# Optimization experiments

Hardware: AMD Instinct MI355X
Metric: run time of the kernel (lower is better)

The kernel has to match this reference:

```python
import math
import jax, jax.numpy as jnp
from jax import lax

D_MODEL = 1024
BATCH = 4
SEQ = 8192
DEPTH = 2

GRID_W = 64
CTX_LEN = 256
N_BRANCH = 4
BRANCH_WIDTH = 256
POOL_WIDTH = 256
POOL_GROUPS = 4
POOL_GROUP_DIM = POOL_WIDTH // POOL_GROUPS
POOL_WINDOWS = (2, 4, 8, 16)
NA_HEADS = 4
NA_HEAD_DIM = 64
NA_WIDTH = NA_HEADS * NA_HEAD_DIM
NA_ROWS = 8
NA_COLS = 16
DIFF_HEADS = 4
DIFF_HEAD_DIM = 32
DIFF_QK_WIDTH = DIFF_HEADS * 2 * DIFF_HEAD_DIM
DIFF_V_WIDTH = DIFF_HEADS * 2 * DIFF_HEAD_DIM
MLA_HEADS = 4
MLA_NOPE_DIM = 64
MLA_ROPE_DIM = 32
MLA_V_DIM = 64
MLA_Q_RANK = 256
MLA_KV_RANK = 128
FFN_HIDDEN = 2816
N_ADA = 9
ROPE_BASE = 10000.0
Q_BLOCK = 128
NORM_EPS = 1e-6
NEG_INF = -1e30
MIX_SPLITS = (POOL_WIDTH, NA_WIDTH, NA_WIDTH, NA_WIDTH, DIFF_QK_WIDTH, DIFF_QK_WIDTH, DIFF_V_WIDTH, MLA_Q_RANK, MLA_KV_RANK, MLA_ROPE_DIM, N_BRANCH * D_MODEL)
MIX_IN_WIDTH = sum(MIX_SPLITS)


def rmsnorm(x, g):
    xf = x.astype(jnp.float32)
    y = xf * lax.rsqrt(jnp.mean(xf * xf, axis=-1, keepdims=True) + NORM_EPS)
    return (y * g.astype(jnp.float32)).astype(x.dtype)


def modulate(xn, shift, scale):
    return xn * (1 + scale) + shift


def swiglu(x, w_in, w_out):
    a, b = jnp.split(x @ w_in, 2, axis=-1)
    return (jax.nn.silu(a) * b) @ w_out


def split_heads(t, h):
    b, n, _ = t.shape
    return t.reshape(b, n, h, -1).transpose(0, 2, 1, 3)


def merge_heads(t):
    b, h, n, d = t.shape
    return t.transpose(0, 2, 1, 3).reshape(b, n, h * d)


def split_mix(proj):
    points, acc = [], 0
    for w in MIX_SPLITS[:-1]:
        acc += w
        points.append(acc)
    return jnp.split(proj, points, axis=-1)


def rope_tables(n, rot_dim):
    t = jnp.arange(n, dtype=jnp.int32)
    pos = jnp.stack([t // GRID_W, t % GRID_W], axis=0).astype(jnp.float32)
    half = rot_dim // 2
    inv = ROPE_BASE ** (-jnp.arange(0, half, 2, dtype=jnp.float32) / half)
    ang = pos[:, :, None] * inv
    return jnp.cos(ang), jnp.sin(ang)


def apply_axial_rope(x, cos, sin):
    half = x.shape[-1] // 2
    quarter = half // 2
    outs = []
    for a in range(2):
        xa = x[..., a * half:(a + 1) * half].astype(jnp.float32)
        x1, x2 = xa[..., :quarter], xa[..., quarter:]
        outs.append(x1 * cos[a] - x2 * sin[a])
        outs.append(x1 * sin[a] + x2 * cos[a])
    return jnp.concatenate(outs, axis=-1).astype(x.dtype)


def sweep_query_blocks(fn, q, axis):
    n = q.shape[axis]
    nb = n // Q_BLOCK
    qb = q.reshape(q.shape[:axis] + (nb, Q_BLOCK) + q.shape[axis + 1:])
    qb = jnp.moveaxis(qb, axis, 0)
    out = lax.map(fn, qb)
    out = jnp.moveaxis(out, 0, 2)
    return out.reshape(out.shape[:2] + (n, out.shape[-1]))


def softmax_attend(q, k, v, scale):
    s = jnp.einsum('bhqd,bhkd->bhqk', q, k).astype(jnp.float32) * scale
    p = jax.nn.softmax(s, axis=-1).astype(v.dtype)
    return jnp.einsum('bhqk,bhkd->bhqd', p, v)


def centred_mean_minus_self(u, w):
    n = u.shape[1]
    cs = jnp.cumsum(u.astype(jnp.float32), axis=1)
    cs = jnp.pad(cs, ((0, 0), (1, 0), (0, 0)))
    i = jnp.arange(n)
    lo = jnp.clip(i - w // 2, 0, n)
    hi = jnp.clip(i - w // 2 + w, 0, n)
    cnt = (hi - lo).astype(jnp.float32)
    mean = (cs[:, hi] - cs[:, lo]) / cnt[None, :, None]
    return mean.astype(u.dtype) - u


def pool_mixer(u, w_grp, scale):
    b, n, _ = u.shape
    ug = u.reshape(b, n, POOL_GROUPS, POOL_GROUP_DIM)
    pooled = jnp.stack([centred_mean_minus_self(ug[:, :, g], w) for g, w in enumerate(POOL_WINDOWS)], axis=2)
    y = jnp.einsum('bngc,gce->bnge', pooled, w_grp).reshape(b, n, POOL_WIDTH)
    return y * scale


def neighbourhood_attention(q, k, v, kc, vc, rpb):
    b, h, n, dh = q.shape
    rows = n // GRID_W
    kr = min(NA_ROWS, rows)
    scale = dh ** -0.5
    r = jnp.arange(rows)
    key_rows = jnp.clip(r - kr // 2, 0, rows - kr)[:, None] + jnp.arange(kr)[None, :]
    j = jnp.arange(GRID_W)
    col_start = jnp.clip(j - NA_COLS // 2, 0, GRID_W - NA_COLS)
    col_ok = (j[None, :] >= col_start[:, None]) & (j[None, :] < col_start[:, None] + NA_COLS)
    dr = key_rows - r[:, None]
    dc = jnp.clip(j[None, :] - j[:, None] + NA_COLS - 1, 0, 2 * NA_COLS - 2)
    bias = jnp.take(rpb[:, dr + NA_ROWS - 1], dc, axis=-1).astype(jnp.float32)
    bias = jnp.where(col_ok, bias, NEG_INF).transpose(0, 1, 3, 2, 4)
    qg = q.reshape(b, h, rows, GRID_W, dh)
    kg = k.reshape(b, h, rows, GRID_W, dh)[:, :, key_rows]
    vg = v.reshape(b, h, rows, GRID_W, dh)[:, :, key_rows]
    s_loc = jnp.einsum('bhrqd,bhrikd->bhrqik', qg, kg).astype(jnp.float32) * scale + bias[None]
    s_ctx = jnp.einsum('bhrqd,bhld->bhrql', qg, kc).astype(jnp.float32) * scale
    n_loc = kr * GRID_W
    s = jnp.concatenate([s_loc.reshape(b, h, rows, GRID_W, n_loc), s_ctx], axis=-1)
    p = jax.nn.softmax(s, axis=-1).astype(v.dtype)
    p_loc = p[..., :n_loc].reshape(b, h, rows, GRID_W, kr, GRID_W)
    out = jnp.einsum('bhrqik,bhrikd->bhrqd', p_loc, vg) + jnp.einsum('bhrql,bhld->bhrqd', p[..., n_loc:], vc)
    return out.reshape(b, h, n, dh)


def diff_heads(t):
    b, n, _ = t.shape
    return t.reshape(b, n, DIFF_HEADS, 2, DIFF_HEAD_DIM).transpose(0, 2, 3, 1, 4)


def diff_attend(q, k, v, lam):
    s = jnp.einsum('bhcqd,bhckd->bhcqk', q, k).astype(jnp.float32) * DIFF_HEAD_DIM ** -0.5
    p = jax.nn.softmax(s, axis=-1)
    w = (p[:, :, 0] - lam * p[:, :, 1]).astype(v.dtype)
    return jnp.einsum('bhqk,bhke->bhqe', w, v)


def mla_project(qa, kva, kr, lp, rope):
    q = split_heads(rmsnorm(qa, lp['mla_q_norm_g']) @ lp['mla_w_qb'], MLA_HEADS)
    kv = split_heads(rmsnorm(kva, lp['mla_kv_norm_g']) @ lp['mla_w_kvb'], MLA_HEADS)
    q_nope, q_rope = q[..., :MLA_NOPE_DIM], q[..., MLA_NOPE_DIM:]
    k_nope, v = kv[..., :MLA_NOPE_DIM], kv[..., MLA_NOPE_DIM:]
    kr = kr[:, None]
    if rope is not None:
        q_rope = apply_axial_rope(q_rope, *rope)
        kr = apply_axial_rope(kr, *rope)
    q = jnp.concatenate([q_nope, q_rope], axis=-1)
    k = jnp.concatenate([k_nope, jnp.broadcast_to(kr, k_nope.shape[:-1] + (MLA_ROPE_DIM,))], axis=-1)
    return q, k, v


def merge_branches(ys, gate, w_branch, w_out):
    b, n, _ = gate.shape
    g = jax.nn.sigmoid(gate).reshape(b, n, N_BRANCH, D_MODEL)
    merged = g[:, :, 0] * (ys[0] @ w_branch[0])
    for i in range(1, N_BRANCH):
        merged = merged + g[:, :, i] * (ys[i] @ w_branch[i])
    return merged @ w_out


def token_mixing(u, uc, lp, lam_init, rope_diff, rope_mla, ctx_out):
    (a_pool, a_nq, a_nk, a_nv, a_dq, a_dk, a_dv, a_mq, a_mkv, a_mkr, a_gate) = split_mix(u @ lp['mix_w_in'])
    (c_pool, c_nq, c_nk, c_nv, c_dq, c_dk, c_dv, c_mq, c_mkv, c_mkr, c_gate) = split_mix(uc @ lp['mix_w_in'])
    y_pool = pool_mixer(a_pool, lp['pool_w'], lp['pool_scale'])
    nk_c, nv_c = split_heads(c_nk, NA_HEADS), split_heads(c_nv, NA_HEADS)
    y_na = merge_heads(neighbourhood_attention(split_heads(a_nq, NA_HEADS), split_heads(a_nk, NA_HEADS), split_heads(a_nv, NA_HEADS), nk_c, nv_c, lp['na_rpb']))
    dl = lp['diff_lambda'].astype(jnp.float32)
    lam = jnp.exp(jnp.sum(dl[0] * dl[1])) - jnp.exp(jnp.sum(dl[2] * dl[3])) + lam_init
    dq = apply_axial_rope(diff_heads(a_dq), *rope_diff)
    dk = apply_axial_rope(diff_heads(a_dk), *rope_diff)
    dv = split_heads(a_dv, DIFF_HEADS)
    dq_c, dk_c, dv_c = diff_heads(c_dq), diff_heads(c_dk), split_heads(c_dv, DIFF_HEADS)
    dk_all = jnp.concatenate([dk, dk_c], axis=3)
    dv_all = jnp.concatenate([dv, dv_c], axis=2)
    d_out = sweep_query_blocks(lambda qb: diff_attend(qb, dk_all, dv_all, lam), dq, axis=3)
    def diff_post(o):
        return merge_heads(rmsnorm(o, lp['diff_subln_g']) * (1.0 - lam_init))
    y_diff = diff_post(d_out)
    mla_scale = (MLA_NOPE_DIM + MLA_ROPE_DIM) ** -0.5
    mq, mk, mv = mla_project(a_mq, a_mkv, a_mkr, lp, rope_mla)
    mq_c, mk_c, mv_c = mla_project(c_mq, c_mkv, c_mkr, lp, None)
    mk_all = jnp.concatenate([mk, mk_c], axis=2)
    mv_all = jnp.concatenate([mv, mv_c], axis=2)
    y_mla = merge_heads(sweep_query_blocks(lambda qb: softmax_attend(qb, mk_all, mv_all, mla_scale), mq, axis=2))
    y = merge_branches([y_pool, y_na, y_diff, y_mla], a_gate, lp['branch_w_out'], lp['mix_w_out'])
    if not ctx_out:
        return y, None
    yc_pool = pool_mixer(c_pool, lp['pool_w'], lp['pool_scale'])
    yc_na = merge_heads(softmax_attend(split_heads(c_nq, NA_HEADS), nk_c, nv_c, NA_HEAD_DIM ** -0.5))
    yc_diff = diff_post(diff_attend(dq_c, dk_c, dv_c, lam))
    yc_mla = merge_heads(softmax_attend(mq_c, mk_c, mv_c, mla_scale))
    yc = merge_branches([yc_pool, yc_na, yc_diff, yc_mla], c_gate, lp['branch_w_out'], lp['mix_w_out'])
    return y, yc


def trunk_layer(h, hc, ada_lat, ada_ctx, lp, lam_init, rope_diff, rope_mla, ctx_out):
    m = jnp.split(ada_lat[:, None, :], N_ADA, axis=-1)
    mc = jnp.split(ada_ctx[None, :], N_ADA, axis=-1)

    def ffn_update(t, mod, sub, ffn_idx):
        tn = modulate(rmsnorm(t, lp['norm_g'][sub]), mod[3 * sub], mod[3 * sub + 1])
        return t + 0.5 * mod[3 * sub + 2] * swiglu(tn, lp['ffn_w_in'][ffn_idx], lp['ffn_w_out'][ffn_idx])

    h = ffn_update(h, m, 0, 0)
    hc = ffn_update(hc, mc, 0, 0)
    u = modulate(rmsnorm(h, lp['norm_g'][1]), m[3], m[4])
    uc = modulate(rmsnorm(hc, lp['norm_g'][1]), mc[3], mc[4])
    y, yc = token_mixing(u, uc, lp, lam_init, rope_diff, rope_mla, ctx_out)
    h = h + m[5] * y
    h = ffn_update(h, m, 2, 1)
    if ctx_out:
        hc = hc + mc[5] * yc
        hc = ffn_update(hc, mc, 2, 1)
    return h, hc


def setup_inputs(seed: int = 0) -> dict:
    key = jax.random.key(seed)
# ... rest of the reference not shown
```

## Files before the change

### kernel.hip

```cpp
#include <hip/hip_runtime.h>
#include <hip/hip_cooperative_groups.h>
#include <cstdio>
namespace cg = cooperative_groups;

#define LAS __attribute__((address_space(3)))
typedef unsigned short bf16_t;
typedef short bf16x8 __attribute__((ext_vector_type(8)));
typedef short s16x4 __attribute__((ext_vector_type(4)));
typedef float f32x4 __attribute__((ext_vector_type(4)));
typedef float f32x16 __attribute__((ext_vector_type(16)));
typedef unsigned u32x4 __attribute__((ext_vector_type(4)));
typedef unsigned u32x2 __attribute__((ext_vector_type(2)));

#ifndef PROBE_MASK
#define PROBE_MASK 0
#endif
#ifndef N_LAUNCH_MODE
#define N_LAUNCH_MODE 1
#endif

constexpr int RL = 32768, RA = 33792, FH = 2816;
constexpr int PJW = 2304;
constexpr int C_NQ = 256, C_NK = 512, C_NV = 768, C_DQ = 1024, C_DK = 1280, C_DV = 1536, C_MQ = 1792, C_MKV = 2048, C_MKR = 2176;
constexpr float LOG2E = 1.4426950408889634f;
// ... 135 lines not shown
#define PG8_STAGE(bufoff, gbase, voff) do { _Pragma("unroll") for (int _i = 0; _i < 2; ++_i) \
        __builtin_amdgcn_global_load_lds((const unsigned*)((const char*)(gbase) + (voff)[_i]), (LAS unsigned*)(lds + (bufoff) + ldsw + _i * 8192), 16, 0, 0); } while (0)
#define PG8_LDA(dst, b, h) do { _Pragma("unroll") for (int m = 0; m < 4; ++m) _Pragma("unroll") for (int k = 0; k < 2; ++k) dst[m][k] = *(const LAS bf16x8*)(lds + PG8_SA(b, h) + aoff + m * 2048 + k * 1024); } while (0)
#define PG8_LDB(dst, b, h) do { _Pragma("unroll") for (int n = 0; n < 2; ++n) _Pragma("unroll") for (int k = 0; k < 2; ++k) dst[n][k] = *(const LAS bf16x8*)(lds + PG8_SB(b, h) + boff + n * 2048 + k * 1024); } while (0)
#define PG8_MMA(ai, bj, At, Bt) do { __builtin_amdgcn_s_setprio(1); _Pragma("unroll") for (int m = 0; m < 4; ++m) _Pragma("unroll") for (int n = 0; n < 2; ++n) _Pragma("unroll") for (int k = 0; k < 2; ++k) \
        acc[ai][bj][m][n] = __builtin_amdgcn_mfma_f32_16x16x32_bf16(Bt[n][k], At[m][k], acc[ai][bj][m][n], 0, 0, 0); __builtin_amdgcn_s_setprio(0); } while (0)
#define PG8_WAIT_V(n) asm volatile("s_waitcnt vmcnt(" #n ")" ::: "memory")
#define PG8_WAIT_L(n) asm volatile("s_waitcnt lgkmcnt(" #n ")" ::: "memory")
#define PG8_BAR __builtin_amdgcn_s_barrier()
#define PG8_SCHED __builtin_amdgcn_sched_barrier(0)
    Unit cur, nxt; int ui = 0;
    if (!S.next(0, cur)) return;
    f32x4 acc[2][2][4][2];
#pragma unroll
    for (int a = 0; a < 2; ++a)
#pragma unroll
        for (int b = 0; b < 2; ++b)
#pragma unroll
            for (int m = 0; m < 4; ++m)
#pragma unroll
                for (int n = 0; n < 2; ++n) acc[a][b][m][n] = (f32x4){0.f, 0.f, 0.f, 0.f};
    bf16x8 At[4][2], B0[2][2], B1[2][2];
    const char* cA = (const char*)g.A + (size_t)cur.pm * tstepA; const char* cB = (const char*)g.Bt + (size_t)cur.pn * tstepB;
    PG8_STAGE(PG8_SB(0, 0), cB, voffB); PG8_STAGE(PG8_SA(0, 0), cA, voffA); PG8_STAGE(PG8_SB(0, 1), cB + hstepB, voffB); PG8_STAGE(PG8_SA(0, 1), cA + hstepA, voffA);
    if (wr == 1) PG8_BAR;
    PG8_WAIT_V(4); PG8_BAR;
    PG8_STAGE(PG8_SB(1, 0), cB + kstep, voffB); PG8_STAGE(PG8_SA(1, 0), cA + kstep, voffA); PG8_STAGE(PG8_SB(1, 1), cB + hstepB + kstep, voffB);
    PG8_WAIT_V(6); PG8_BAR;
    for (;;) {
        const bool has_next = S.next(ui + 1, nxt);
        const char* nA = has_next ? (const char*)g.A + (size_t)nxt.pm * tstepA : cA; const char* nB = has_next ? (const char*)g.Bt + (size_t)nxt.pn * tstepB : cB;
        for (int t = 0; t < nt; t += 2) {
            const bool last = (t == nt - 2);
            const char* a1 = cA + (size_t)(t + 1) * kstep;
            const char* a2 = last ? nA : cA + (size_t)(t + 2) * kstep; const char* b2 = last ? nB : cB + (size_t)(t + 2) * kstep;
            const char* a3 = a2 + kstep; const char* b3 = b2 + kstep;
            PG8_LDB(B0, 0, 0); PG8_SCHED; PG8_LDA(At, 0, 0); PG8_STAGE(PG8_SA(1, 1), a1 + hstepA, voffA);
            PG8_WAIT_L(8); PG8_BAR; PG8_WAIT_L(0); PG8_MMA(0, 0, At, B0); PG8_BAR; PG8_SCHED;
            PG8_LDB(B1, 0, 1); PG8_STAGE(PG8_SB(0, 0), b2, voffB);
            PG8_BAR; PG8_WAIT_L(0); PG8_MMA(0, 1, At, B1); PG8_BAR;
            PG8_LDA(At, 0, 1); PG8_STAGE(PG8_SA(0, 0), a2, voffA);
            PG8_BAR; PG8_WAIT_L(0); PG8_MMA(1, 0, At, B0); PG8_BAR; PG8_SCHED;
            PG8_STAGE(PG8_SB(0, 1), b2 + hstepB, voffB);
            PG8_WAIT_V(6); PG8_BAR; PG8_MMA(1, 1, At, B1); PG8_BAR;
            PG8_LDB(B0, 1, 0); PG8_SCHED; PG8_LDA(At, 1, 0); PG8_STAGE(PG8_SA(0, 1), a2 + hstepA, voffA);
            PG8_WAIT_L(8); PG8_BAR; PG8_WAIT_L(0); PG8_MMA(0, 0, At, B0); PG8_BAR; PG8_SCHED;
            PG8_LDB(B1, 1, 1); PG8_STAGE(PG8_SB(1, 0), b3, voffB);
            PG8_BAR; PG8_WAIT_L(0); PG8_MMA(0, 1, At, B1); PG8_BAR;
            PG8_LDA(At, 1, 1); PG8_STAGE(PG8_SA(1, 0), a3, voffA);
            PG8_BAR; PG8_WAIT_L(0); PG8_MMA(1, 0, At, B0); PG8_BAR; PG8_SCHED;
            PG8_STAGE(PG8_SB(1, 1), b3 + hstepB, voffB);
            PG8_WAIT_V(6); PG8_BAR; PG8_MMA(1, 1, At, B1); PG8_BAR;
            if constexpr (Epi::HOOK) { if ((((t + 2) & 3) == 0) && !last) E.hook(acc, cur, (t + 2) >> 2, wr, wc, fr, fq); }
        }
        E(acc, cur, wr, wc, fr, fq);
        if (!has_next) break;
#pragma unroll
        for (int a = 0; a < 2; ++a)
#pragma unroll
            for (int b = 0; b < 2; ++b)
#pragma unroll
                for (int m = 0; m < 4; ++m)
#pragma unroll
                    for (int n = 0; n < 2; ++n) acc[a][b][m][n] = (f32x4){0.f, 0.f, 0.f, 0.f};
        cur = nxt; cA = nA; cB = nB; ++ui;
    }
    PG8_WAIT_V(0);
    if (wr == 0) PG8_BAR;
    PG8_BAR;
#undef PG8_SA
#undef PG8_SB
#undef PG8_STAGE
#undef PG8_LDA
#undef PG8_LDB
#undef PG8_MMA
#undef PG8_WAIT_V
#undef PG8_WAIT_L
#undef PG8_BAR
#undef PG8_SCHED
}
}
using pg8::Unit;

struct EpiSwiglu {
    static constexpr bool HOOK = false;
    static constexpr bool PERM = true;
    bf16_t* HID;
    __device__ __forceinline__ void operator()(const f32x4 (&acc)[2][2][4][2], const Unit& u, int wr, int wc, int fr, int fq) const {
        const int row0 = u.pm * 256 + wr * 64 + fr, col0 = u.pn * 128 + wc * 32 + 8 * fq;
#pragma unroll
        for (int ai = 0; ai < 2; ++ai)
#pragma unroll
            for (int m = 0; m < 4; ++m) {
                const int row = row0 + ai * 128 + m * 16;
                float hv[8];
#pragma unroll
                for (int n = 0; n < 2; ++n)
#pragma unroll
                    for (int j = 0; j < 4; ++j) { const float a = acc[ai][0][m][n][j], b = acc[ai][1][m][n][j]; hv[4 * n + j] = a * sigmoidf_(a) * b; }
                u32x4 w; w.x = cvt_pk_bf16(hv[0], hv[1]); w.y = cvt_pk_bf16(hv[2], hv[3]); w.z = cvt_pk_bf16(hv[4], hv[5]); w.w = cvt_pk_bf16(hv[6], hv[7]);
                *(u32x4*)(HID + (size_t)row * FH + col0) = w;
            }
    }
};
struct EpiResid {
    static constexpr bool HOOK = false;
    static constexpr bool PERM = false;
    float* Hl; float* Hc; const float* gate; float coef;
    __device__ __forceinline__ void operator()(const f32x4 (&acc)[2][2][4][2], const Unit& u, int wr, int wc, int fr, int fq) const {
        const int row0 = u.pm * 256 + wr * 64 + fr, col0 = u.pn * 256 + wc * 32 + 4 * fq;
#pragma unroll
        for (int ai = 0; ai < 2; ++ai)
#pragma unroll
            for (int m = 0; m < 4; ++m) {
                const int row = row0 + ai * 128 + m * 16;
                float* hp = row < RL ? Hl + (size_t)row * 1024 : Hc + (size_t)(row - RL) * 1024;
                const float* gp = gate + (row < RL ? (row >> 13) : 4) * 9216;
#pragma unroll
                for (int bj = 0; bj < 2; ++bj)
#pragma unroll
                    for (int n = 0; n < 2; ++n) {
                        const int c = col0 + bj * 128 + n * 16;
                        const f32x4 g4 = *(const f32x4*)(gp + c); f32x4 h4 = *(const f32x4*)(hp + c);
                        h4 += (g4 * coef) * acc[ai][bj][m][n];
                        *(f32x4*)(hp + c) = h4;
                    }
            }
    }
};
struct EpiPJ {
    static constexpr bool HOOK = false;
    static constexpr bool PERM = true;
    bf16_t* PJ; unsigned char* G8;
    __device__ __forceinline__ void operator()(const f32x4 (&acc)[2][2][4][2], const Unit& u, int wr, int wc, int fr, int fq) const {
        const int row0 = u.pm * 256 + wr * 64 + fr, c0 = wc * 32 + 8 * fq;
        if (u.pn < 9) {
#pragma unroll
            for (int ai = 0; ai < 2; ++ai)
#pragma unroll
                for (int m = 0; m < 4; ++m) {
                    const int row = row0 + ai * 128 + m * 16;
#pragma unroll
                    for (int bj = 0; bj < 2; ++bj) {
                        const f32x4 v0 = acc[ai][bj][m][0], v1 = acc[ai][bj][m][1];
                        u32x4 w; w.x = cvt_pk_bf16(v0[0], v0[1]); w.y = cvt_pk_bf16(v0[2], v0[3]); w.z = cvt_pk_bf16(v1[0], v1[1]); w.w = cvt_pk_bf16(v1[2], v1[3]);
                        *(u32x4*)(PJ + (size_t)row * PJW + u.pn * 256 + bj * 128 + c0) = w;
                    }
                }
        } else {
#pragma unroll
            for (int ai = 0; ai < 2; ++ai)
#pragma unroll
                for (int m = 0; m < 4; ++m) {
                    const int row = row0 + ai * 128 + m * 16;
#pragma unroll
                    for (int bj = 0; bj < 2; ++bj) {
                        unsigned q[8];
#pragma unroll
                        for (int n = 0; n < 2; ++n)
#pragma unroll
                            for (int j = 0; j < 4; ++j) { int v = (int)(sigmoidf_(acc[ai][bj][m][n][j]) * 256.0f); q[4 * n + j] = (unsigned)(v > 255 ? 255 : v); }
                        u32x2 w; w.x = q[0] | (q[1] << 8) | (q[2] << 16) | (q[3] << 24); w.y = q[4] | (q[5] << 8) | (q[6] << 16) | (q[7] << 24);
                        *(u32x2*)(G8 + (size_t)row * 4096 + (u.pn - 9) * 256 + bj * 128 + c0) = w;
                    }
                }
        }
    }
};
struct EpiMLA {
    static constexpr bool HOOK = false;
    static constexpr bool PERM = true;
    bf16_t *MQ, *MK, *MV; const float* RSTD; const float2* RT;
    __device__ __forceinline__ void operator()(const f32x4 (&acc)[2][2][4][2], const Unit& u, int wr, int wc, int fr, int fq) const {
        const int row0 = u.pm * 256 + wr * 64 + fr;
#pragma unroll
        for (int bj = 0; bj < 2; ++bj) {
            const int cg0 = u.pn * 256 + bj * 128 + wc * 32;
            if (cg0 >= 896) continue;
#pragma unroll
            for (int ai = 0; ai < 2; ++ai)
#pragma unroll
                for (int m = 0; m < 4; ++m) {
                    __builtin_amdgcn_sched_barrier(0);
                    const int row = row0 + ai * 128 + m * 16;
                    float v[8];
                    if (cg0 < 384) {
                        const float rs = RSTD[row * 2];
#pragma unroll
                        for (int n = 0; n < 2; ++n)
#pragma unroll
                            for (int j = 0; j < 4; ++j) v[4 * n + j] = acc[ai][bj][m][n][j] * rs;
                        const int d0 = cg0 % 96;
                        if (d0 == 64) {
                            const bool lat = row < RL; const int t = row & 8191; const int pos = (fq >> 1) ? (t & 63) : (t >> 6); const bool isx2 = fq & 1;
#pragma unroll
                            for (int e = 0; e < 8; ++e) {
                                const float pr = shflx(v[e], 16);
                                const float2 cs = RT[pos * 8 + e];
                                const float r = isx2 ? (pr * cs.y + v[e] * cs.x) : (v[e] * cs.x - pr * cs.y);
                                v[e] = lat ? r : v[e];
                            }
                        }
                        u32x4 w; w.x = cvt_pk_bf16(v[0], v[1]); w.y = cvt_pk_bf16(v[2], v[3]); w.z = cvt_pk_bf16(v[4], v[5]); w.w = cvt_pk_bf16(v[6], v[7]);
                        *(u32x4*)(MQ + (size_t)row * 384 + cg0 + 8 * fq) = w;
                    } else {
                        const float rs = RSTD[row * 2 + 1];
#pragma unroll
                        for (int n = 0; n < 2; ++n)
#pragma unroll
                            for (int j = 0; j < 4; ++j) v[4 * n + j] = acc[ai][bj][m][n][j] * rs;
                        const int cp = cg0 - 384, hd = cp >> 7, d0 = cp & 127;
                        u32x4 w; w.x = cvt_pk_bf16(v[0], v[1]); w.y = cvt_pk_bf16(v[2], v[3]); w.z = cvt_pk_bf16(v[4], v[5]); w.w = cvt_pk_bf16(v[6], v[7]);
                        if (d0 < 64) *(u32x4*)(MK + (size_t)row * 384 + hd * 96 + d0 + 8 * fq) = w;
                        else *(u32x4*)(MV + (size_t)row * 256 + hd * 64 + (d0 - 64) + 8 * fq) = w;
                    }
                }
        }
    }
};
struct EpiMerge {
    static constexpr bool PERM = true, HOOK = true;
    const unsigned char* G8; bf16_t* MG;
    __device__ __forceinline__ void hook(f32x4 (&acc)[2][2][4][2], const Unit& u, int nb, int wr, int wc, int fr, int fq) const {
        const int row0 = u.pm * 256 + wr * 64 + fr, c0 = u.pn * 256 + wc * 32 + 8 * fq;
#pragma unroll
        for (int ai = 0; ai < 2; ++ai)
#pragma unroll
            for (int m = 0; m < 4; ++m) {
                const int row = row0 + ai * 128 + m * 16;
#pragma unroll
                for (int bj = 0; bj < 2; ++bj) {
                    __builtin_amdgcn_sched_barrier(0);
                    const unsigned char* gp = G8 + (size_t)row * 4096 + nb * 1024 + c0 + bj * 128;
                    const u32x2 ga = *(const u32x2*)(gp - 1024), gb = *(const u32x2*)gp;
#pragma unroll
                    for (int e = 0; e < 8; ++e) { const unsigned qa = ((e < 4 ? ga.x : ga.y) >> (8 * (e & 3))) & 255u, qb = ((e < 4 ? gb.x : gb.y) >> (8 * (e & 3))) & 255u;
                        acc[ai][bj][m][e >> 2][e & 3] *= ((float)qa + 0.5f) * fast_rcp((float)qb + 0.5f); }
                }
            }
    }
    __device__ __forceinline__ void operator()(const f32x4 (&acc)[2][2][4][2], const Unit& u, int wr, int wc, int fr, int fq) const {
        const int row0 = u.pm * 256 + wr * 64 + fr, c0 = u.pn * 256 + wc * 32 + 8 * fq;
#pragma unroll
        for (int ai = 0; ai < 2; ++ai)
#pragma unroll
            for (int m = 0; m < 4; ++m) {
                const int row = row0 + ai * 128 + m * 16;
#pragma unroll
                for (int bj = 0; bj < 2; ++bj) {
                    __builtin_amdgcn_sched_barrier(0);
                    const int c = c0 + bj * 128;
                    const u32x2 gq = *(const u32x2*)(G8 + (size_t)row * 4096 + 3 * 1024 + c);
                    float v[8];
#pragma unroll
                    for (int e = 0; e < 8; ++e) { const unsigned q = ((e < 4 ? gq.x : gq.y) >> (8 * (e & 3))) & 255u; v[e] = ((float)q + 0.5f) * (1.0f / 256.0f) * acc[ai][bj][m][e >> 2][e & 3]; }
                    u32x4 w; w.x = cvt_pk_bf16(v[0], v[1]); w.y = cvt_pk_bf16(v[2], v[3]); w.z = cvt_pk_bf16(v[4], v[5]); w.w = cvt_pk_bf16(v[6], v[7]);
                    *(u32x4*)(MG + (size_t)row * 1024 + c) = w;
                }
            }
    }
};

template <class F>
__device__ __forceinline__ void wt_rows64(bf16_t* dst, int K, F srcval, int ldd = 0) {
    if (ldd == 0) ldd = K;
    const int tid_ = opaque_tid(); const int nl = tid_ & 63, kq = tid_ >> 6;
    for (int k0 = kq * 8; k0 < K; k0 += 64) {
        float v[8];
#pragma unroll
        for (int j = 0; j < 8; ++j) v[j] = srcval(nl, k0 + j);
        u32x4 w; w.x = cvt_pk_bf16(v[0], v[1]); w.y = cvt_pk_bf16(v[2], v[3]); w.z = cvt_pk_bf16(v[4], v[5]); w.w = cvt_pk_bf16(v[6], v[7]);
        *(u32x4*)(dst + (size_t)nl * ldd + k0) = w;
    }
}

__device__ void layer_prep_phase(PK p, int l, LAS unsigned char* lds) {
    unsigned char* ws = p->ws;
    const int nW = 404, nItems = nW + (l == 0 ? 288 + 1 : 0);
    for (int it = opaque_bid(); it < nItems; it += opaque_gdim()) {
        if (it < 176) {
            const int f = it / 88, j = it % 88; const float* src = p->ffn_w_in + ((size_t)(l * 2 + f) * 1024) * 5632;
            bf16_t* dst = (bf16_t*)(ws + OFF_W1) + ((size_t)f * 5632 + j * 64) * 1024;
            wt_rows64(dst, 1024, [&](int nl, int k) { const int np = j * 64 + nl, pn = np >> 8, wi = np & 255; const int col = wi < 128 ? pn * 128 + wi : FH + pn * 128 + (wi - 128); return src[(size_t)k * 5632 + col]; });
        } else if (it < 208) {
            const int q = it - 176, f = q / 16, j = q % 16; const float* src = p->ffn_w_out + ((size_t)(l * 2 + f) * FH) * 1024;
            bf16_t* dst = (bf16_t*)(ws + OFF_W2) + ((size_t)f * 1024 + j * 64) * FH;
            wt_rows64(dst, FH, [&](int nl, int k) { return src[(size_t)k * 1024 + j * 64 + nl]; });
        } else if (it < 308) {
            const int j = it - 208; const float* src = p->mix_w_in + (size_t)l * 1024 * 6304;
            bf16_t* dst = (bf16_t*)(ws + OFF_WM) + (size_t)j * 64 * 1024;
            wt_rows64(dst, 1024, [&](int nl, int k) { const int np = j * 64 + nl; const int col = np < 2208 ? np : (np < 2304 ? -1 : np - 96); return col < 0 ? 0.f : src[(size_t)k * 6304 + col]; });
        } else if (it < 324) {
            const int j = it - 308; const float* src = p->mix_w_out + (size_t)l * 1024 * 1024;
            bf16_t* dst = (bf16_t*)(ws + OFF_WO) + (size_t)j * 64 * 1024;
            wt_rows64(dst, 1024, [&](int nl, int k) { return src[(size_t)k * 1024 + j * 64 + nl]; });
        } else if (it < 372) {
            const int q = it - 324, bi = 1 + q / 16, j = q % 16; const float* src = p->branch_w_out + ((size_t)(l * 4 + bi) * 256) * 1024;
            bf16_t* dst = (bf16_t*)(ws + OFF_WB) + (size_t)j * 64 * 1024 + bi * 256;
            wt_rows64(dst, 256, [&](int nl, int k) { return src[(size_t)k * 1024 + j * 64 + nl]; }, 1024);
        } else if (it < 388) {
            const int j = it - 372; const float* wb = p->branch_w_out + ((size_t)(l * 4) * 256) * 1024; const float* pw = p->pool_w + (size_t)l * 4 * 64 * 64; const float* ps = p->pool_scale + l * 256;
            bf16_t* dst = (bf16_t*)(ws + OFF_WB) + (size_t)j * 64 * 1024;
            wt_rows64(dst, 256, [&](int nl, int k) { const int gI = k >> 6, n = j * 64 + nl; const float* pr = pw + (size_t)k * 64; float s = 0.f;
                for (int e = 0; e < 64; ++e) s += pr[e] * ps[gI * 64 + e] * wb[(size_t)(gI * 64 + e) * 1024 + n]; return s; }, 1024);
        } else if (it < 404) {
            const int j = it - 388; const float* wq = p->mla_w_qb + (size_t)l * 256 * 384; const float* wk = p->mla_w_kvb + (size_t)l * 128 * 512;
            const float* gq = p->mla_q_norm_g + l * 256; const float* gk = p->mla_kv_norm_g + l * 128;
            bf16_t* dst = (bf16_t*)(ws + OFF_WL) + (size_t)j * 64 * 384;
            wt_rows64(dst, 384, [&](int nl, int k) { const int n = j * 64 + nl;
                if (n < 384) return k < 256 ? gq[k] * wq[(size_t)k * 384 + n] : 0.f;
                if (n < 896) return k >= 256 ? gk[k - 256] * wk[(size_t)(k - 256) * 512 + (n - 384)] : 0.f;
                return 0.f; });
        } else if (it < 404 + 288) {
            const int q = it - 404, ll = q / 144, cb = q % 144;
            LAS float* sc = (LAS float*)lds;
            LAS float* red = (LAS float*)(lds + 5 * 1024 * 4);
            __syncthreads();
            for (int i = opaque_tid(); i < 5 * 1024; i += 512) { const int r = i >> 10, k = i & 1023; const float cv = r < 4 ? p->c[r * 1024 + k] : p->c_ctx[k]; sc[i] = cv * sigmoidf_(cv); }
            __syncthreads();
            const int jl = opaque_tid() & 63, kg = opaque_tid() >> 6; const int col = cb * 64 + jl;
            const float* wsrc = p->ada_w + (size_t)ll * 1024 * 9216 + col;
            float a0 = 0.f, a1 = 0.f, a2 = 0.f, a3 = 0.f, a4 = 0.f;
            for (int k = kg * 128; k < kg * 128 + 128; ++k) { const float wv = wsrc[(size_t)k * 9216]; a0 += sc[k] * wv; a1 += sc[1024 + k] * wv; a2 += sc[2048 + k] * wv; a3 += sc[3072 + k] * wv; a4 += sc[4096 + k] * wv; }
            red[(kg * 5 + 0) * 64 + jl] = a0; red[(kg * 5 + 1) * 64 + jl] = a1; red[(kg * 5 + 2) * 64 + jl] = a2; red[(kg * 5 + 3) * 64 + jl] = a3; red[(kg * 5 + 4) * 64 + jl] = a4;
            __syncthreads();
            if (opaque_tid() < 320) { const int r = opaque_tid() >> 6; float s = p->ada_b[ll * 9216 + col];
                for (int q2 = 0; q2 < 8; ++q2) s += red[(q2 * 5 + r) * 64 + jl];
                ((float*)(ws + OFF_MOD))[(size_t)(ll * 5 + r) * 9216 + col] = s; }
        } else {
            for (int i = opaque_tid(); i < 1024; i += 512) { const int pos = i >> 3, fi = i & 7; const float inv = exp2f(-(float)fi * 0.125f * 13.287712379549449f); const float ang = (float)pos * inv;
                ((float2*)(ws + OFF_ROPE))[i] = make_float2(cosf(ang), sinf(ang)); }
        }
    }
}

__device__ void norm_mod_phase(const float* srcL, const float* srcC, float* cpyL, float* cpyC, const float* g, const float* mod, bf16_t* TN, int nrows) {
    const int tid_ = opaque_tid(); const int lane = tid_ & 63, gw = opaque_bid() * 8 + (tid_ >> 6), nw = opaque_gdim() * 8;
    for (int row = gw; row < nrows; row += nw) {
        const bool lat = row < RL;
        const float* sp = lat ? srcL + (size_t)row * 1024 : srcC + (size_t)(row - RL) * 1024;
        const float* mp = mod + (lat ? (row >> 13) : 4) * 9216;
        f32x4 v[4]; float ss = 0.f;
// ... 115 lines not shown
    u32x4 rk0, rk1 = (u32x4){0u, 0u, 0u, 0u}, rv;
#define TILE_ROW(t) ((t) < nloc ? (b * 8192 + 64 * (loc0 + (t))) : (RL + b * 256 + 64 * ((t) - nloc)))
#define LOAD_TILE(t) do { const size_t _tb = (size_t)TILE_ROW(t); rk0 = *(const u32x4*)(Kp + (_tb + kr0) * ldk + kc0 * 8); \
        if (hask1) rk1 = *(const u32x4*)(Kp + (_tb + kr1) * ldk + kc1 * 8); rv = *(const u32x4*)(Vp + (_tb + vr) * ldv + vc * 8); } while (0)
#define STORE_TILE(buf) do { LAS unsigned char* _kb = lds + (buf) * BUFSZ; *(LAS u32x4*)(_kb + kr0 * KSTR + kc0 * 16) = rk0; \
        if (hask1) *(LAS u32x4*)(_kb + kr1 * KSTR + kc1 * 16) = rk1; *(LAS u32x4*)(_kb + KBUF + vr * VSTR + vc * 16) = rv; } while (0)

    float mrun[NCOMP], lsum[NCOMP]; f32x16 O[NCOMP][2];
#pragma unroll
    for (int c = 0; c < NCOMP; ++c) { mrun[c] = -1e30f; lsum[c] = 0.f;
#pragma unroll
        for (int dt = 0; dt < 2; ++dt)
#pragma unroll
            for (int r = 0; r < 16; ++r) O[c][dt][r] = 0.f; }
    bf16x8 P[NCOMP][2][2];
#pragma unroll
    for (int c = 0; c < NCOMP; ++c)
#pragma unroll
        for (int kt = 0; kt < 2; ++kt)
#pragma unroll
            for (int s2 = 0; s2 < 2; ++s2) P[c][kt][s2] = (bf16x8){0, 0, 0, 0, 0, 0, 0, 0};

    LOAD_TILE(0); STORE_TILE(0); __syncthreads();
    const int koff = l32 * KSTR + g * 16;
    const int i16 = lane & 15, tq = i16 >> 2, tp = i16 & 3, blk = (lane >> 4) & 1;
    const int voff = (4 * g + tq) * VSTR + (16 * blk + 4 * tp) * 2;
#define PV_TILE(buf) do { LAS unsigned char* _vb = lds + (buf) * BUFSZ + KBUF + voff; \
        _Pragma("unroll") for (int kt = 0; kt < 2; ++kt) { bf16x8 vf[2][2]; \
            _Pragma("unroll") for (int s2 = 0; s2 < 2; ++s2) _Pragma("unroll") for (int dt = 0; dt < 2; ++dt) { LAS unsigned char* vp = _vb + (32 * kt + 16 * s2) * VSTR + dt * 64; \
                const s16x4 lo = __builtin_amdgcn_ds_read_tr16_b64_v4i16((LAS s16x4*)vp); const s16x4 hi = __builtin_amdgcn_ds_read_tr16_b64_v4i16((LAS s16x4*)(vp + 8 * VSTR)); \
                vf[s2][dt] = __builtin_shufflevector(lo, hi, 0, 1, 2, 3, 4, 5, 6, 7); } \
            _Pragma("unroll") for (int s2 = 0; s2 < 2; ++s2) _Pragma("unroll") for (int dt = 0; dt < 2; ++dt) _Pragma("unroll") for (int c = 0; c < NCOMP; ++c) O[c][dt] = MFMA32(vf[s2][dt], P[c][kt][s2], O[c][dt]); } } while (0)

    bool pend = false; int pbuf = 0, cbuf = 0;
    for (int t = 0; t < nt; ++t) {
        const bool more = (t + 1 < nt);
        if (more) LOAD_TILE(t + 1);
        bool active = true; int krow = 0;
        if (nabias && t < nloc) { krow = loc0 + t; active = (krow >= sw) && (krow < sw + 8); }
        if (active) {
            LAS unsigned char* Kb = lds + cbuf * BUFSZ + koff;
            f32x16 S[NCOMP][2];
#pragma unroll
            for (int c = 0; c < NCOMP; ++c)
#pragma unroll
                for (int kt = 0; kt < 2; ++kt) {
                    bf16x8 kf[NKS];
#pragma unroll
                    for (int ks = 0; ks < NKS; ++ks) kf[ks] = *(const LAS bf16x8*)(Kb + kt * 32 * KSTR + (c * NKS + ks) * 32);
#pragma unroll
                    for (int r = 0; r < 16; ++r) S[c][kt][r] = 0.f;
#pragma unroll
                    for (int ks = 0; ks < NKS; ++ks) S[c][kt] = MFMA32(kf[ks], qf[c * NKS + ks], S[c][kt]);
                }
            if (STAG && late && pend) PV_TILE(pbuf);
#pragma unroll
            for (int c = 0; c < NCOMP; ++c) {
                float mx = -1e30f;
                if (nabias && t < nloc) {
                    const LAS float* bt = (const LAS float*)(lds + BIAS_OFF) + (krow - rw + 7) * 31;
#pragma unroll
                    for (int kt = 0; kt < 2; ++kt)
#pragma unroll
                        for (int r = 0; r < 16; ++r) { const int jk = 32 * kt + (r & 3) + 8 * (r >> 2) + 4 * g; const bool ok = (jk >= cst) && (jk < cst + 16);
                            const float bv = bt[clampi(jk - jq + 15, 0, 30)]; const float xv = ok ? (S[c][kt][r] + bv) : -1e30f; S[c][kt][r] = xv; mx = fmaxf(mx, xv); }
                } else {
#pragma unroll
                    for (int kt = 0; kt < 2; ++kt)
#pragma unroll
                        for (int r = 0; r < 16; r += 2) mx = fmaxf(fmaxf(mx, S[c][kt][r]), S[c][kt][r + 1]);
                }
                mx = fmaxf(mx, shflx(mx, 32));
                const float mnew = fmaxf(mrun[c], mx);
                if (__any(mnew > mrun[c])) {
                    const float alpha = fast_exp2(mrun[c] - mnew); lsum[c] *= alpha;
#pragma unroll
                    for (int dt = 0; dt < 2; ++dt) O[c][dt] *= alpha;
                    mrun[c] = mnew;
                }
                f32x2 rs2 = (f32x2){0.f, 0.f}; const f32x2 m2 = (f32x2){mnew, mnew};
#pragma unroll
                for (int kt = 0; kt < 2; ++kt)
#pragma unroll
                    for (int s2 = 0; s2 < 2; ++s2) { u32x4 pk;
#pragma unroll
                        for (int e = 0; e < 4; ++e) { const f32x2 d = (f32x2){S[c][kt][8 * s2 + 2 * e], S[c][kt][8 * s2 + 2 * e + 1]} - m2;
                            f32x2 ev; ev.x = fast_exp2(d.x); ev.y = fast_exp2(d.y); rs2 += ev; pk[e] = cvt_pk_bf16(ev.x, ev.y); }
                        P[c][kt][s2] = __builtin_bit_cast(bf16x8, pk); }
                lsum[c] += rs2.x + rs2.y;
            }
            if (!(STAG && late)) PV_TILE(cbuf); else { pend = true; pbuf = cbuf; }
        }
        const int nbuf = (cbuf == 2) ? 0 : cbuf + 1;
        if (more) STORE_TILE(nbuf);
        __syncthreads();
        cbuf = nbuf;
    }
    if (STAG && late && pend) PV_TILE(pbuf);
#undef PV_TILE
#undef TILE_ROW
#undef LOAD_TILE
#undef STORE_TILE
    float inv[NCOMP];
#pragma unroll
    for (int c = 0; c < NCOMP; ++c) { const float lt = lsum[c] + shflx(lsum[c], 32); inv[c] = 1.0f / lt; }
    bf16_t* op = (bf16_t*)(ws + OFF_A) + qrow * 1024 + outoff;
    if (MODE == 1) {
        const float li1 = lam * inv[NCOMP - 1]; float ss = 0.f;
#pragma unroll
        for (int dt = 0; dt < 2; ++dt)
#pragma unroll
            for (int r = 0; r < 16; ++r) { const float o = O[0][dt][r] * inv[0] - li1 * O[NCOMP - 1][dt][r]; O[0][dt][r] = o; ss += o * o; }
        ss += shflx(ss, 32);
        const float rstd = rsqrtf(ss * (1.0f / 64.0f) + NEPS) * (1.0f - lam_init);
        const float* sg = p->diff_subln_g + l * 64;
#pragma unroll
        for (int dt = 0; dt < 2; ++dt)
#pragma unroll
            for (int rq = 0; rq < 4; ++rq) { const int dv = 32 * dt + 8 * rq + 4 * g; const f32x4 gg = *(const f32x4*)(sg + dv);
                u32x2 wv; wv.x = cvt_pk_bf16(O[0][dt][4 * rq] * rstd * gg[0], O[0][dt][4 * rq + 1] * rstd * gg[1]); wv.y = cvt_pk_bf16(O[0][dt][4 * rq + 2] * rstd * gg[2], O[0][dt][4 * rq + 3] * rstd * gg[3]);
                *(u32x2*)(op + dv) = wv; }
    } else {
#pragma unroll
        for (int dt = 0; dt < 2; ++dt)
#pragma unroll
            for (int rq = 0; rq < 4; ++rq) { const int dv = 32 * dt + 8 * rq + 4 * g;
                u32x2 wv; wv.x = cvt_pk_bf16(O[0][dt][4 * rq] * inv[0], O[0][dt][4 * rq + 1] * inv[0]); wv.y = cvt_pk_bf16(O[0][dt][4 * rq + 2] * inv[0], O[0][dt][4 * rq + 3] * inv[0]);
                *(u32x2*)(op + dv) = wv; }
    }
    __syncthreads();
}

__device__ void attn_phase(PK p, int l, LAS unsigned char* lds) {
    const float lam_init = (l == 0) ? 0.2f : 0.35550906759502f;
    const float* dl = p->diff_lambda + l * 128;
    float d01 = 0.f, d23 = 0.f;
    for (int i = 0; i < 32; ++i) { d01 += dl[i] * dl[32 + i]; d23 += dl[64 + i] * dl[96 + i]; }
    const float lam = expf(d01) - expf(d23) + lam_init;
    const int nItems = 1536 + (l == 0 ? 48 : 0);
    for (int it = opaque_bid(); it < nItems; it += opaque_gdim()) {
        if (it < 1536) {
            const int ty = it >> 9, idx = it & 511, b = idx >> 7, h = (idx >> 5) & 3, qb = idx & 31;
            if (ty == 0) attn_item<1>(p, l, lds, b, h, qb, false, lam, lam_init);
            else if (ty == 1) attn_item<2>(p, l, lds, b, h, qb, false, lam, lam_init);
            else attn_item<0>(p, l, lds, b, h, qb, false, lam, lam_init);
        } else {
            const int idx = it - 1536, ty = idx >> 4, b = (idx >> 2) & 3, h = idx & 3;
            if (ty == 0) attn_item<1>(p, l, lds, b, h, 0, true, lam, lam_init);
            else if (ty == 1) attn_item<2>(p, l, lds, b, h, 0, true, lam, lam_init);
            else attn_item<0>(p, l, lds, b, h, 0, true, lam, lam_init);
        }
    }
}

constexpr int PH_PER_LAYER = 14, N_PHASES = 2 * PH_PER_LAYER + 1;

__device__ __forceinline__ void run_phase(PK p, int ph, LAS unsigned char* lds, float rcoef) {
    unsigned char* ws = p->ws;
    pg8::StaticOrder S;
    if (ph == N_PHASES - 1) { final_norm_phase(p->out, p->final_norm_g); return; }
    int l = ph / PH_PER_LAYER; const int q = ph % PH_PER_LAYER;
#define OPQL asm volatile("" : "+s"(l))
#define HC ((float*)(ws + OFF_HC))
#define MOD ((const float*)(ws + OFF_MOD) + (size_t)l * 5 * 9216)
#define TN ((bf16_t*)(ws + OFF_A))
#define HID ((bf16_t*)(ws + OFF_B))
#define Mlate ((l == 0) ? RA : RL)
    switch (q) {
    case 0: OPQL; layer_prep_phase(p, l, lds); break;
    case 1: OPQL; if (l == 0) norm_mod_phase(p->x, p->ctx, p->out, HC, p->norm_g + (l * 3 + 0) * 1024, MOD, TN, RA);
            else norm_mod_phase(p->out, HC, nullptr, nullptr, p->norm_g + (l * 3 + 0) * 1024, MOD, TN, RA); break;
    case 2: case 12: { OPQL; const int f = (q == 2) ? 0 : 1; const int M = (q == 2) ? RA : Mlate;
        pg8::Gemm g{TN, (const bf16_t*)(ws + OFF_W1) + (size_t)f * 5632 * 1024, M, 5632, 1024, 1024, 1024}; S.init(M, 5632, opaque_gdim(), opaque_bid());
        EpiSwiglu E{HID}; pg8::gemm_phase(lds, g, S, E); } break;
    case 3: case 13: { OPQL; const int f = (q == 3) ? 0 : 1; const int M = (q == 3) ? RA : Mlate;
        pg8::Gemm g{HID, (const bf16_t*)(ws + OFF_W2) + (size_t)f * 1024 * FH, M, 1024, FH, FH, FH}; S.init(M, 1024, opaque_gdim(), opaque_bid());
        EpiResid E{p->out, HC, MOD + (q == 3 ? 2 : 8) * 1024, 0.5f * rcoef}; pg8::gemm_phase(lds, g, S, E); } break;
    case 4: OPQL; norm_mod_phase(p->out, HC, nullptr, nullptr, p->norm_g + (l * 3 + 1) * 1024, MOD + 3 * 1024, TN, RA); break;
    case 5: { OPQL; pg8::Gemm g{TN, (const bf16_t*)(ws + OFF_WM), RA, 6400, 1024, 1024, 1024}; S.init(RA, 6400, opaque_gdim(), opaque_bid());
        EpiPJ E{(bf16_t*)(ws + OFF_B), ws + OFF_C}; pg8::gemm_phase(lds, g, S, E); } break;
    case 6: prep_phase(p); break;
    case 7: { OPQL; pg8::Gemm g{(const bf16_t*)(ws + OFF_B) + C_MQ, (const bf16_t*)(ws + OFF_WL), RA, 1024, 384, PJW, 384}; S.init(RA, 1024, opaque_gdim(), opaque_bid());
        EpiMLA E{(bf16_t*)(ws + OFF_D), (bf16_t*)(ws + OFF_MK), (bf16_t*)(ws + OFF_MV), (const float*)(ws + OFF_RSTD), (const float2*)(ws + OFF_ROPE)}; pg8::gemm_phase(lds, g, S, E); } break;
    case 8: OPQL; attn_phase(p, l, lds); break;
    case 9: { OPQL; pg8::Gemm g{(const bf16_t*)(ws + OFF_A), (const bf16_t*)(ws + OFF_WB), Mlate, 1024, 1024, 1024, 1024}; S.init(Mlate, 1024, opaque_gdim(), opaque_bid());
        EpiMerge E{ws + OFF_C, (bf16_t*)(ws + OFF_D)}; pg8::gemm_phase(lds, g, S, E); } break;
    case 10: { OPQL; pg8::Gemm g{(const bf16_t*)(ws + OFF_D), (const bf16_t*)(ws + OFF_WO), Mlate, 1024, 1024, 1024, 1024}; S.init(Mlate, 1024, opaque_gdim(), opaque_bid());
        EpiResid E{p->out, HC, MOD + 5 * 1024, rcoef}; pg8::gemm_phase(lds, g, S, E); } break;
    case 11: OPQL; norm_mod_phase(p->out, HC, nullptr, nullptr, p->norm_g + (l * 3 + 2) * 1024, MOD + 6 * 1024, TN, Mlate); break;
    }
#undef OPQL
#undef HC
#undef MOD
#undef TN
#undef HID
#undef Mlate
}

__global__ void __launch_bounds__(512, 2) fwd_megakernel(Params p) {
    extern __shared__ __attribute__((aligned(16))) unsigned char shm[];
    LAS unsigned char* lds = (LAS unsigned char*)shm;
#if N_LAUNCH_MODE == 1
    cg::grid_group grid = cg::this_grid();
    const int ph_lo = p.ph_lo, ph_hi = p.ph_hi;
    volatile LAS unsigned* st = (volatile LAS unsigned*)(lds + pg8::STAGE_BYTES);
    unsigned* bar = (unsigned*)(p.ws + OFF_BAR);
    if (opaque_tid() < 4) st[opaque_tid()] = 0u;
    if (opaque_bid() == 0) for (int i = opaque_tid(); i < XCD_BAR_WORDS; i += 512) bar[i] = 0u;
    __syncthreads();
    for (int ph = ph_lo; ph < ph_hi; ++ph) {
        const int qq = ph % PH_PER_LAYER;
        const int nrep = (PROBE_MASK && ph < N_PHASES - 1 && qq != 6 && ((PROBE_MASK >> qq) & 1)) ? 2 : 1;
        for (int rep = 0; rep < nrep; ++rep) {
            PK pk = (PK)__builtin_amdgcn_kernarg_segment_ptr();
            asm volatile("" : "+s"(pk));
            run_phase(pk, ph, lds, rep ? 0.0f : 1.0f);
            if (ph == ph_lo && rep == 0) { grid.sync(); xcd_barrier_post(bar); }
            else if (ph + 1 < ph_hi || rep + 1 < nrep) xcd_barrier(bar, st);
        }
    }
#else
    const int ph_lo = p.ph_lo, ph_hi = p.ph_hi;
    for (int ph = ph_lo; ph < ph_hi; ++ph) { PK pk = (PK)__builtin_amdgcn_kernarg_segment_ptr(); asm volatile("" : "+s"(pk)); run_phase(pk, ph, lds, 1.0f); }
#endif
}

extern "C" void kernel_launch(void* const* d_in, const int* in_sizes, int n_in, void* d_out, int out_size, void* d_ws, size_t ws_size, hipStream_t stream) {
    constexpr int LDS_BYTES = pg8::STAGE_BYTES + 16;
    static int grid_blocks = 0;
    if (grid_blocks == 0) {
        if (n_in != 22 || ws_size < WS_END) { fprintf(stderr, "kernel_launch: unexpected inputs (n_in %d, ws %zu < %zu)\n", n_in, ws_size, (size_t)WS_END); grid_blocks = -1; return; }
        int dev = 0, cus = 0, per_cu = 0;
        hipGetDevice(&dev); hipDeviceGetAttribute(&cus, hipDeviceAttributeMultiprocessorCount, dev);
        if (hipFuncSetAttribute((const void*)fwd_megakernel, hipFuncAttributeMaxDynamicSharedMemorySize, LDS_BYTES) != hipSuccess) { fprintf(stderr, "hipFuncSetAttribute failed\n"); grid_blocks = -1; return; }
        if (hipOccupancyMaxActiveBlocksPerMultiprocessor(&per_cu, (const void*)fwd_megakernel, 512, LDS_BYTES) != hipSuccess || per_cu < 1) per_cu = 1;
        (void)hipGetLastError();
        grid_blocks = cus * 1;
    }
    if (grid_blocks < 0) return;
    Params hp{};
    const float** pp = (const float**)&hp;
    for (int i = 0; i < 22; ++i) pp[i] = (const float*)d_in[i];
    hp.out = (float*)d_out; hp.ws = (unsigned char*)d_ws;
#if N_LAUNCH_MODE == 1
    hp.ph_lo = 0; hp.ph_hi = N_PHASES;
    void* args[] = {&hp};
    hipError_t e = hipLaunchCooperativeKernel((const void*)fwd_megakernel, dim3(grid_blocks), dim3(512), args, LDS_BYTES, stream);
    if (e != hipSuccess) fprintf(stderr, "cooperative launch failed: %s (grid %d)\n", hipGetErrorString(e), grid_blocks);
#else
    for (int ph = 0; ph < N_PHASES; ++ph) { hp.ph_lo = ph; hp.ph_hi = ph + 1; hipLaunchKernelGGL(fwd_megakernel, dim3(grid_blocks), dim3(512), LDS_BYTES, stream, hp); }
#endif
}
```

Baseline: 7.627 ms.

## Tile the gate byte buffer and batch gate loads in merge epilogue

Stores the 8-bit sigmoid gate buffer in a tiled 16-row by 32-column block layout instead of row-major 4096-byte rows, so one wave's gate accesses fall in nearby memory. The merge hook and epilogue now issue all gate loads for a 128-row slab up front, before the arithmetic, and drop the per-iteration scheduling barriers. This lets the loads overlap instead of serialising. The attention softmax splits subtract, exp2 and pack into separate passes to give the scheduler independent work. A probe-related scale argument is also tied to the probe mask. The cost is more live registers in the epilogues.

```diff
diff --git a/kernel.hip b/kernel.hip
--- a/kernel.hip
+++ b/kernel.hip
@@ -241,6 +241,8 @@
 }
 using pg8::Unit;
 
+__device__ __forceinline__ size_t g8_off(int row, int colg) { return ((size_t)(row >> 4) * 128 + (colg >> 5)) * 512 + (row & 15) * 32 + (colg & 31); }
+
 struct EpiSwiglu {
     static constexpr bool HOOK = false;
     static constexpr bool PERM = true;
@@ -320,7 +322,7 @@
 #pragma unroll
                             for (int j = 0; j < 4; ++j) { int v = (int)(sigmoidf_(acc[ai][bj][m][n][j]) * 256.0f); q[4 * n + j] = (unsigned)(v > 255 ? 255 : v); }
                         u32x2 w; w.x = q[0] | (q[1] << 8) | (q[2] << 16) | (q[3] << 24); w.y = q[4] | (q[5] << 8) | (q[6] << 16) | (q[7] << 24);
-                        *(u32x2*)(G8 + (size_t)row * 4096 + (u.pn - 9) * 256 + bj * 128 + c0) = w;
+                        *(u32x2*)(G8 + g8_off(row, (u.pn - 9) * 256 + bj * 128 + c0)) = w;
                     }
                 }
         }
@@ -383,40 +385,45 @@
     __device__ __forceinline__ void hook(f32x4 (&acc)[2][2][4][2], const Unit& u, int nb, int wr, int wc, int fr, int fq) const {
         const int row0 = u.pm * 256 + wr * 64 + fr, c0 = u.pn * 256 + wc * 32 + 8 * fq;
 #pragma unroll
-        for (int ai = 0; ai < 2; ++ai)
-#pragma unroll
-            for (int m = 0; m < 4; ++m) {
-                const int row = row0 + ai * 128 + m * 16;
-#pragma unroll
-                for (int bj = 0; bj < 2; ++bj) {
-                    __builtin_amdgcn_sched_barrier(0);
-                    const unsigned char* gp = G8 + (size_t)row * 4096 + nb * 1024 + c0 + bj * 128;
-                    const u32x2 ga = *(const u32x2*)(gp - 1024), gb = *(const u32x2*)gp;
-#pragma unroll
-                    for (int e = 0; e < 8; ++e) { const unsigned qa = ((e < 4 ? ga.x : ga.y) >> (8 * (e & 3))) & 255u, qb = ((e < 4 ? gb.x : gb.y) >> (8 * (e & 3))) & 255u;
+        for (int ai = 0; ai < 2; ++ai) {
+            u32x2 ga[4][2], gb[4][2];
+#pragma unroll
+            for (int m = 0; m < 4; ++m)
+#pragma unroll
+                for (int bj = 0; bj < 2; ++bj) { const int row = row0 + ai * 128 + m * 16, c = c0 + bj * 128;
+                    ga[m][bj] = *(const u32x2*)(G8 + g8_off(row, (nb - 1) * 1024 + c)); gb[m][bj] = *(const u32x2*)(G8 + g8_off(row, nb * 1024 + c)); }
+#pragma unroll
+            for (int m = 0; m < 4; ++m)
+#pragma unroll
+                for (int bj = 0; bj < 2; ++bj)
+#pragma unroll
+                    for (int e = 0; e < 8; ++e) { const unsigned qa = ((e < 4 ? ga[m][bj].x : ga[m][bj].y) >> (8 * (e & 3))) & 255u, qb = ((e < 4 ? gb[m][bj].x : gb[m][bj].y) >> (8 * (e & 3))) & 255u;
                         acc[ai][bj][m][e >> 2][e & 3] *= ((float)qa + 0.5f) * fast_rcp((float)qb + 0.5f); }
-                }
-            }
+            __builtin_amdgcn_sched_barrier(0);
+        }
     }
     __device__ __forceinline__ void operator()(const f32x4 (&acc)[2][2][4][2], const Unit& u, int wr, int wc, int fr, int fq) const {
         const int row0 = u.pm * 256 + wr * 64 + fr, c0 = u.pn * 256 + wc * 32 + 8 * fq;
 #pragma unroll
-        for (int ai = 0; ai < 2; ++ai)
-#pragma unroll
-            for (int m = 0; m < 4; ++m) {
-                const int row = row0 + ai * 128 + m * 16;
+        for (int ai = 0; ai < 2; ++ai) {
+            u32x2 gq[4][2];
+#pragma unroll
+            for (int m = 0; m < 4; ++m)
+#pragma unroll
+                for (int bj = 0; bj < 2; ++bj) gq[m][bj] = *(const u32x2*)(G8 + g8_off(row0 + ai * 128 + m * 16, 3 * 1024 + c0 + bj * 128));
+#pragma unroll
+            for (int m = 0; m < 4; ++m)
 #pragma unroll
                 for (int bj = 0; bj < 2; ++bj) {
-                    __builtin_amdgcn_sched_barrier(0);
-                    const int c = c0 + bj * 128;
-                    const u32x2 gq = *(const u32x2*)(G8 + (size_t)row * 4096 + 3 * 1024 + c);
+                    const int row = row0 + ai * 128 + m * 16, c = c0 + bj * 128;
                     float v[8];
 #pragma unroll
-                    for (int e = 0; e < 8; ++e) { const unsigned q = ((e < 4 ? gq.x : gq.y) >> (8 * (e & 3))) & 255u; v[e] = ((float)q + 0.5f) * (1.0f / 256.0f) * acc[ai][bj][m][e >> 2][e & 3]; }
+                    for (int e = 0; e < 8; ++e) { const unsigned q = ((e < 4 ? gq[m][bj].x : gq[m][bj].y) >> (8 * (e & 3))) & 255u; v[e] = ((float)q + 0.5f) * (1.0f / 256.0f) * acc[ai][bj][m][e >> 2][e & 3]; }
                     u32x4 w; w.x = cvt_pk_bf16(v[0], v[1]); w.y = cvt_pk_bf16(v[2], v[3]); w.z = cvt_pk_bf16(v[4], v[5]); w.w = cvt_pk_bf16(v[6], v[7]);
                     *(u32x4*)(MG + (size_t)row * 1024 + c) = w;
                 }
-            }
+            __builtin_amdgcn_sched_barrier(0);
+        }
     }
 };
 
@@ -698,10 +705,17 @@
 #pragma unroll
                 for (int kt = 0; kt < 2; ++kt)
 #pragma unroll
+                    for (int r = 0; r < 16; r += 2) { const f32x2 d = (f32x2){S[c][kt][r], S[c][kt][r + 1]} - m2; S[c][kt][r] = d.x; S[c][kt][r + 1] = d.y; }
+#pragma unroll
+                for (int kt = 0; kt < 2; ++kt)
+#pragma unroll
+                    for (int r = 0; r < 16; ++r) S[c][kt][r] = fast_exp2(S[c][kt][r]);
+#pragma unroll
+                for (int kt = 0; kt < 2; ++kt)
+#pragma unroll
                     for (int s2 = 0; s2 < 2; ++s2) { u32x4 pk;
 #pragma unroll
-                        for (int e = 0; e < 4; ++e) { const f32x2 d = (f32x2){S[c][kt][8 * s2 + 2 * e], S[c][kt][8 * s2 + 2 * e + 1]} - m2;
-                            f32x2 ev; ev.x = fast_exp2(d.x); ev.y = fast_exp2(d.y); rs2 += ev; pk[e] = cvt_pk_bf16(ev.x, ev.y); }
+                        for (int e = 0; e < 4; ++e) { const f32x2 ev = (f32x2){S[c][kt][8 * s2 + 2 * e], S[c][kt][8 * s2 + 2 * e + 1]}; rs2 += ev; pk[e] = cvt_pk_bf16(ev.x, ev.y); }
                         P[c][kt][s2] = __builtin_bit_cast(bf16x8, pk); }
                 lsum[c] += rs2.x + rs2.y;
             }
@@ -830,7 +844,7 @@
         for (int rep = 0; rep < nrep; ++rep) {
             PK pk = (PK)__builtin_amdgcn_kernarg_segment_ptr();
             asm volatile("" : "+s"(pk));
-            run_phase(pk, ph, lds, rep ? 0.0f : 1.0f);
+            run_phase(pk, ph, lds, (PROBE_MASK & 0x2408) ? (rep ? 0.0f : 1.0f) : 1.0f);
             if (ph == ph_lo && rep == 0) { grid.sync(); xcd_barrier_post(bar); }
             else if (ph + 1 < ph_hi || rep + 1 < nrep) xcd_barrier(bar, st);
         }
```

Result: faster. 7.377 ms (-3.3%).
